# Kernel optimization log

Hardware: AMD Instinct MI355X
Metric: run time of the kernel (lower is better)

## Reference

```python
import math
import jax
import jax.numpy as jnp
from jax import lax
import numpy as np

D_MODEL = 1024
BATCH = 2
SEQ = 8192
DEPTH = 1

N_MEM = 256
HEAD_DIM = 64
NSA_HEADS = 8
NSA_KV_HEADS = 2
NSA_GROUP = NSA_HEADS // NSA_KV_HEADS
NSA_WIDTH = NSA_HEADS * HEAD_DIM
KV_WIDTH = NSA_KV_HEADS * HEAD_DIM
RWKV_HEADS = 8
RWKV_WIDTH = RWKV_HEADS * HEAD_DIM
MIX_WIDTH = NSA_WIDTH + RWKV_WIDTH
CMP_LEN = 32
CMP_STRIDE = 16
CMP_HIDDEN = 256
SEL_BLOCK = 64
SEL_TOP = 16
WINDOW = 512
Q_BLOCK = 128
DECAY_LORA = 64
AAA_LORA = 64
GATE_LORA = 128
N_BUCKETS = 32
MAX_DISTANCE = 2048
XATTN_HEADS = 4
XATTN_HEAD = D_MODEL // XATTN_HEADS
D_FF = -(-(8 * D_MODEL) // (3 * 256)) * 256
RMS_EPS = 1e-6
LNX_EPS = 64e-5
FORCE_SCORE = 1e4
NEG_SCORE = -1e9
NSA_SIZES = (NSA_WIDTH,) + (KV_WIDTH,) * 6 + (NSA_HEADS * 3,)
RWKV_SIZES = (RWKV_WIDTH,) * 3 + (DECAY_LORA, AAA_LORA, GATE_LORA)
NSA_COLS = sum(NSA_SIZES)
RWKV_COLS = sum(RWKV_SIZES)
IN_COLS = NSA_COLS + RWKV_COLS


def _split(z, sizes):
    return jnp.split(z, np.cumsum(sizes)[:-1].tolist(), axis=-1)


def rms_norm(x, g):
    x32 = x.astype(jnp.float32)
    y = x32 * lax.rsqrt(jnp.mean(x32 * x32, axis=-1, keepdims=True) + RMS_EPS)
    return (y * g.astype(jnp.float32)).astype(x.dtype)


def masked_softmax(s, mask):
    s = jnp.where(mask, s.astype(jnp.float32), -1e30)
    m = jnp.max(s, axis=-1, keepdims=True)
    e = jnp.where(mask, jnp.exp(s - m), 0.0)
    return e / jnp.maximum(jnp.sum(e, axis=-1, keepdims=True), 1e-30)


def t5_bucket(dist):
    n = jnp.maximum(dist, 0)
    max_exact = N_BUCKETS // 2
    nf = jnp.maximum(n, 1).astype(jnp.float32)
    large = max_exact + (jnp.log(nf / max_exact) / math.log(MAX_DISTANCE / max_exact)
                         * (N_BUCKETS - max_exact)).astype(jnp.int32)
    return jnp.where(n < max_exact, n, jnp.minimum(large, N_BUCKETS - 1))


def nsa_compress(kv, pe, w1, b1, w2):
    B, T = kv.shape[:2]
    n_cmp = (T - CMP_LEN) // CMP_STRIDE + 1
    idx = np.arange(n_cmp)[:, None] * CMP_STRIDE + np.arange(CMP_LEN)[None, :]
    blk = kv[:, idx] + pe[None, None, :, None, :]
    blk = jnp.transpose(blk, (0, 3, 1, 2, 4)).reshape(B, NSA_KV_HEADS, n_cmp, CMP_LEN * HEAD_DIM)
    return jax.nn.gelu(blk @ w1 + b1) @ w2


def nsa_attention(q, k_cmp, v_cmp, k_sel, v_sel, k_win, v_win, gate_logits, rel_bias,
                  pe_k, pe_v, ck_w1, ck_b1, ck_w2, cv_w1, cv_b1, cv_w2):
    B, T = q.shape[:2]
    Hkv, G, dh = NSA_KV_HEADS, NSA_GROUP, HEAD_DIM
    qh = (q.reshape(B, T, Hkv, G, dh) * (dh ** -0.5)).transpose(0, 2, 3, 1, 4)
    kvh = lambda a: a.reshape(B, T, Hkv, dh)
    Kc = nsa_compress(kvh(k_cmp), pe_k, ck_w1, ck_b1, ck_w2)
    Vc = nsa_compress(kvh(v_cmp), pe_v, cv_w1, cv_b1, cv_w2)
    n_cmp = Kc.shape[2]
    cmp_start = np.arange(n_cmp) * CMP_STRIDE
    cmp_end = cmp_start + CMP_LEN - 1
    n_sel = T // SEL_BLOCK
    n_top = min(SEL_TOP, n_sel)
    sel_start = np.arange(n_sel) * SEL_BLOCK
    overlap = jnp.asarray(((cmp_start[:, None] <= sel_start[None, :] + SEL_BLOCK - 1)
                           & (cmp_end[:, None] >= sel_start[None, :])).astype(np.float32))
    Ks = kvh(k_sel).reshape(B, n_sel, SEL_BLOCK, Hkv, dh).transpose(0, 3, 1, 2, 4)
    Vs = kvh(v_sel).reshape(B, n_sel, SEL_BLOCK, Hkv, dh).transpose(0, 3, 1, 2, 4)
    pad = ((0, 0), (0, 0), (WINDOW, 0), (0, 0))
    Kw = jnp.pad(kvh(k_win).transpose(0, 2, 1, 3), pad)
    Vw = jnp.pad(kvh(v_win).transpose(0, 2, 1, 3), pad)
    gates = jax.nn.sigmoid(gate_logits).reshape(B, T, Hkv, G, 3).transpose(0, 2, 3, 1, 4)
    table = rel_bias.T.reshape(Hkv, G, N_BUCKETS)
    bi = jnp.arange(B)[:, None, None, None]
    hi = jnp.arange(Hkv)[None, :, None, None]
    h6 = jnp.arange(Hkv)[None, :, None, None, None, None]
    g6 = jnp.arange(G)[None, None, :, None, None, None]
    blk_id = jnp.arange(n_sel)

    def query_block(qb):
        q0 = qb * Q_BLOCK
        qblk = lax.dynamic_slice_in_dim(qh, q0, Q_BLOCK, axis=3)
        t = q0 + jnp.arange(Q_BLOCK)
        dist_c = t[:, None] - cmp_end[None, :]
        s = jnp.einsum('bhgqd,bhcd->bhgqc', qblk, Kc).astype(jnp.float32) + table[:, :, t5_bucket(dist_c)]
        p_c = masked_softmax(s, dist_c >= 0)
        o_c = jnp.einsum('bhgqc,bhcd->bhgqd', p_c.astype(Vc.dtype), Vc)
        imp = jnp.einsum('bhgqc,cj->bhqj', p_c, overlap)
        cur = t // SEL_BLOCK
        forced = (blk_id[None] == 0) | (blk_id[None] == cur[:, None]) | (blk_id[None] == cur[:, None] - 1)
        valid = blk_id[None] * SEL_BLOCK <= t[:, None]
        score = jnp.where(valid, jnp.where(forced, FORCE_SCORE, imp), NEG_SCORE)
        _, idx = lax.top_k(score, n_top)
        kg = Ks[bi, hi, idx]
        vg = Vs[bi, hi, idx]
        kpos = idx[..., None] * SEL_BLOCK + jnp.arange(SEL_BLOCK)
        dist_s = t[None, None, :, None, None] - kpos
        bias_s = table[h6, g6, t5_bucket(dist_s)[:, :, None]]
        s = jnp.einsum('bhgqd,bhqnkd->bhgqnk', qblk, kg).astype(jnp.float32) + bias_s
        s = s.reshape(B, Hkv, G, Q_BLOCK, -1)
        mask_s = (dist_s >= 0)[:, :, None].reshape(B, Hkv, 1, Q_BLOCK, -1)
        p_s = masked_softmax(s, mask_s)
        o_s = jnp.einsum('bhgqm,bhqmd->bhgqd', p_s.astype(vg.dtype), vg.reshape(B, Hkv, Q_BLOCK, -1, dh))
        kw = lax.dynamic_slice_in_dim(Kw, q0, Q_BLOCK + WINDOW, axis=2)
        vw = lax.dynamic_slice_in_dim(Vw, q0, Q_BLOCK + WINDOW, axis=2)
        spos = q0 - WINDOW + jnp.arange(Q_BLOCK + WINDOW)
        dist_w = t[:, None] - spos[None, :]
        mask_w = (dist_w >= 0) & (dist_w < WINDOW) & (spos[None, :] >= 0)
        s = jnp.einsum('bhgqd,bhkd->bhgqk', qblk, kw).astype(jnp.float32) + table[:, :, t5_bucket(dist_w)]
        p_w = masked_softmax(s, mask_w)
        o_w = jnp.einsum('bhgqk,bhkd->bhgqd', p_w.astype(vw.dtype), vw)
        g = lax.dynamic_slice_in_dim(gates, q0, Q_BLOCK, axis=3)
        return g[..., 0:1] * o_c + g[..., 1:2] * o_s + g[..., 2:3] * o_w

    out = lax.map(query_block, jnp.arange(T // Q_BLOCK))
    return out.transpose(1, 0, 4, 2, 3, 5).reshape(B, T, NSA_WIDTH)


def rwkv7_time_mix(r, k, v, wd, ad, gd, w0, w_up, a0, a_up, g_up, k_k, k_a, r_k, lnx_w, lnx_b):
    B, T, _ = r.shape
    f32 = jnp.float32
    heads = lambda z: z.reshape(B, T, RWKV_HEADS, HEAD_DIM)
    w_log = -jax.nn.softplus(-(w0 + jnp.tanh(wd) @ w_up)) - 0.5
    decay = jnp.exp(-jnp.exp(w_log.astype(f32)))
    a = jax.nn.sigmoid(a0 + ad @ a_up)
    g = jax.nn.sigmoid(gd) @ g_up
    kk = heads(k * k_k).astype(f32)
    kk = kk * lax.rsqrt(jnp.maximum(jnp.sum(kk * kk, axis=-1, keepdims=True), 1e-24))
    k = k * (1 + (a - 1) * k_a)
    tm = lambda z: jnp.swapaxes(heads(z).astype(f32), 0, 1)
    xs = (tm(r), tm(decay), tm(k), tm(v), jnp.swapaxes(-kk, 0, 1),
          jnp.swapaxes(kk * heads(a).astype(f32), 0, 1))

    def step(S, inp):
        r_t, w_t, k_t, v_t, a_t, b_t = inp
        sa = jnp.einsum('bhvk,bhk->bhv', S, a_t)
        S = S * w_t[:, :, None, :] + sa[..., None] * b_t[:, :, None, :] + v_t[..., None] * k_t[:, :, None, :]
        return S, jnp.einsum('bhvk,bhk->bhv', S, r_t)

    S0 = jnp.zeros((B, RWKV_HEADS, HEAD_DIM, HEAD_DIM), f32)
    _, y = lax.scan(step, S0, xs)
    y = jnp.swapaxes(y, 0, 1)
    mean = jnp.mean(y, axis=-1, keepdims=True)
    var = jnp.mean(jnp.square(y - mean), axis=-1, keepdims=True)
    y = ((y - mean) * lax.rsqrt(var + LNX_EPS)).reshape(B, T, RWKV_WIDTH) * lnx_w + lnx_b
    bonus = jnp.sum(heads(r) * heads(k) * r_k, axis=-1, keepdims=True) * heads(v)
    y = (y + bonus.reshape(B, T, RWKV_WIDTH).astype(f32)) * g.astype(f32)
    return y.astype(r.dtype)


def memory_cross_attention(h, mem, w_q, w_kv, w_o):
    B, T, _ = h.shape
    M = mem.shape[1]
    q = (h @ w_q).reshape(B, T, XATTN_HEADS, XATTN_HEAD)
    kv = mem @ w_kv
    k = kv[..., :D_MODEL].reshape(B, M, XATTN_HEADS, XATTN_HEAD)
    v = kv[..., D_MODEL:].reshape(B, M, XATTN_HEADS, XATTN_HEAD)
    s = jnp.einsum('bthd,bmhd->bhtm', q, k).astype(jnp.float32) * (XATTN_HEAD ** -0.5)
    p = jax.nn.softmax(s, axis=-1)
    o = jnp.einsum('bhtm,bmhd->bthd', p.astype(v.dtype), v).reshape(B, T, D_MODEL)
    return o @ w_o


def hybrid_layer(x, mem, rel_bias, norm_mix_g, w_in, nsa_gate_b, cmp_pe_k, cmp_pe_v,
                 cmp_k_w1, cmp_k_b1, cmp_k_w2, cmp_v_w1, cmp_v_b1, cmp_v_w2,
                 rwkv_mu, rwkv_w0, rwkv_w_up, rwkv_a0, rwkv_a_up, rwkv_g_up,
                 rwkv_k_k, rwkv_k_a, rwkv_r_k, rwkv_lnx_w, rwkv_lnx_b, w_out,
                 norm_x_g, norm_mem_g, w_q_x, w_kv_x, w_o_x,
                 norm_ffn_g, w_gate, w_up, w_down):
    proj = rms_norm(x, norm_mix_g) @ w_in
    nsa_part = proj[..., :NSA_COLS]
    rw = proj[..., NSA_COLS:]
    rw_prev = jnp.pad(rw[:, :-1], ((0, 0), (1, 0), (0, 0)))
    rw = rw + (rw_prev - rw) * rwkv_mu
    q, kc, vc, ks, vs, kw, vw, gl = _split(nsa_part, NSA_SIZES)
    r, k, v, wd, ad, gd = _split(rw, RWKV_SIZES)
    o_nsa = nsa_attention(q, kc, vc, ks, vs, kw, vw, gl + nsa_gate_b, rel_bias,
                          cmp_pe_k, cmp_pe_v, cmp_k_w1, cmp_k_b1, cmp_k_w2, cmp_v_w1, cmp_v_b1, cmp_v_w2)
    o_rwkv = rwkv7_time_mix(r, k, v, wd, ad, gd, rwkv_w0, rwkv_w_up, rwkv_a0, rwkv_a_up, rwkv_g_up,
                            rwkv_k_k, rwkv_k_a, rwkv_r_k, rwkv_lnx_w, rwkv_lnx_b)
    x = x + jnp.concatenate([o_nsa, o_rwkv], axis=-1) @ w_out
    x = x + memory_cross_attention(rms_norm(x, norm_x_g), rms_norm(mem, norm_mem_g), w_q_x, w_kv_x, w_o_x)
    h = rms_norm(x, norm_ffn_g)
    return x + (jax.nn.silu(h @ w_gate) * (h @ w_up)) @ w_down


def setup_inputs(seed: int = 0) -> dict:
    key = jax.random.key(seed)
# ... rest of the reference not shown
```

## Files before the change

kernel.hip:

```cpp
#include <hip/hip_runtime.h>
#include <hip/hip_cooperative_groups.h>
#include <cstdio>
#include <cstdint>
namespace cg = cooperative_groups;

#define LAS __attribute__((address_space(3)))
#define GAS __attribute__((address_space(1)))
typedef unsigned short bf16_t;
typedef short bf16x8 __attribute__((ext_vector_type(8)));
typedef float f32x4 __attribute__((ext_vector_type(4)));
typedef float f32x2 __attribute__((ext_vector_type(2)));
typedef float f32x16 __attribute__((ext_vector_type(16)));
typedef unsigned u32x4 __attribute__((ext_vector_type(4)));
typedef unsigned u32x2 __attribute__((ext_vector_type(2)));

constexpr int NB = 2, T_ = 8192, M_ = NB * T_, D_ = 1024;
constexpr int NSA_COLS = 1304, RW_COLS = 1792, IN_COLS = 3096;
constexpr int PN_LD = 1536, PR_LD = 1792, NIN = 3328;
constexpr int DFF = 2816;
constexpr float RMS_EPS = 1e-6f;
constexpr float LOG2E = 1.4426950408889634f;
constexpr float QK_C = 0.125f * LOG2E;

constexpr size_t MiB = 1u << 20;
// ... 274 lines not shown
struct EpiGelu {
    static constexpr bool AFTER_DRAIN = false;
    bf16_t* O; const float* cb;
    __device__ __forceinline__ void operator()(const Acc& acc, const Unit& u, int wr, int wc, int fr, int fq) const {
        const int row0 = u.pm * BM + wr * 64 + fr, col0 = u.pn * BM + wc * 32 + 8 * fq;
#pragma unroll
        for (int ai = 0; ai < 2; ++ai)
#pragma unroll
            for (int m = 0; m < 4; ++m) { const int row = row0 + ai * HALF + m * 16;
#pragma unroll
                for (int bj = 0; bj < 2; ++bj) { const int c = col0 + bj * HALF; float o[8];
#pragma unroll
                    for (int i = 0; i < 8; ++i) { const float z = acc[ai][bj][m][i >> 2][i & 3] + cb[c + i];
                        const float t = 0.7978845608028654f * (z + 0.044715f * z * z * z);
                        const float th = 1.0f - 2.0f * __builtin_amdgcn_rcpf(1.0f + __expf(2.0f * t));
                        o[i] = 0.5f * z * (1.0f + th); }
                    u32x4 w; w.x = cvt_pk_bf16(o[0], o[1]); w.y = cvt_pk_bf16(o[2], o[3]); w.z = cvt_pk_bf16(o[4], o[5]); w.w = cvt_pk_bf16(o[6], o[7]);
                    *(u32x4*)(O + (size_t)row * 256 + c) = w; } }
    }
};

struct EpiRowScale {
    static constexpr bool AFTER_DRAIN = false;
    bf16_t* O; const float* SS; float qscale;
    __device__ __forceinline__ void operator()(const Acc& acc, const Unit& u, int wr, int wc, int fr, int fq) const {
        const int row0 = u.pm * BM + wr * 64 + fr, col0 = u.pn * BM + wc * 32 + 8 * fq;
#pragma unroll
        for (int ai = 0; ai < 2; ++ai)
#pragma unroll
            for (int m = 0; m < 4; ++m) { const int row = row0 + ai * HALF + m * 16; const float rs = row_rs(SS, row) * qscale;
#pragma unroll
                for (int bj = 0; bj < 2; ++bj) { const f32x4 v0 = acc[ai][bj][m][0] * rs, v1 = acc[ai][bj][m][1] * rs;
                    u32x4 w; w.x = cvt_pk_bf16(v0[0], v0[1]); w.y = cvt_pk_bf16(v0[2], v0[3]); w.z = cvt_pk_bf16(v1[0], v1[1]); w.w = cvt_pk_bf16(v1[2], v1[3]);
                    *(u32x4*)(O + (size_t)row * D_ + col0 + bj * HALF) = w; } }
    }
};
struct EpiFinalNorm {
    static constexpr bool AFTER_DRAIN = true;
    const bf16_t* baseb; const float* gin; float* out; const float* gain; float* xs; unsigned* cnt;
    __device__ __forceinline__ void fused(Acc& acc, const Unit& u, int wr, int wc, int fr, int fq, LAS unsigned char* lds, int wid, int lane) const {
        LAS float* P = (LAS float*)lds;
        LAS float* S = (LAS float*)(lds + 4096);
        const int row0 = u.pm * BM + wr * 64 + fr, col0 = u.pn * BM + wc * 32 + 8 * fq;
#pragma unroll
        for (int ai = 0; ai < 2; ++ai)
#pragma unroll
            for (int m = 0; m < 4; ++m) { const size_t off = (size_t)(row0 + ai * HALF + m * 16) * D_ + col0; float ss = 0.f;
#pragma unroll
                for (int bj = 0; bj < 2; ++bj) { f32x4 b0, b1; load_base8(nullptr, baseb, rcp4(*(const f32x4*)(gin + col0 + bj * HALF)), rcp4(*(const f32x4*)(gin + col0 + bj * HALF + 4)), true, off + bj * HALF, b0, b1);
                    const f32x4 x0 = b0 + acc[ai][bj][m][0], x1 = b1 + acc[ai][bj][m][1];
                    acc[ai][bj][m][0] = x0; acc[ai][bj][m][1] = x1;
                    ss += (x0[0] * x0[0] + x0[1] * x0[1]) + (x0[2] * x0[2] + x0[3] * x0[3]) + (x1[0] * x1[0] + x1[1] * x1[1]) + (x1[2] * x1[2] + x1[3] * x1[3]); }
                ss += __shfl_xor(ss, 16); ss += __shfl_xor(ss, 32);
                if (fq == 0) P[(ai * HALF + wr * 64 + m * 16 + fr) * 4 + wc] = ss; }
        asm volatile("s_waitcnt lgkmcnt(0)" ::: "memory"); __builtin_amdgcn_s_barrier(); asm volatile("" ::: "memory");
        const int row = wid * 32 + (lane & 31);
        if (lane < 32) { const f32x4 pp = *(const LAS f32x4*)(P + row * 4);
            __hip_atomic_store(xs + (size_t)(u.pm * BM + row) * 4 + u.pn, (pp[0] + pp[1]) + (pp[2] + pp[3]), __ATOMIC_RELAXED, __HIP_MEMORY_SCOPE_AGENT); }
        asm volatile("s_waitcnt vmcnt(0)" ::: "memory");
        if (lane == 0) __hip_atomic_fetch_add(cnt + 64 * u.pm, 1u, __ATOMIC_RELAXED, __HIP_MEMORY_SCOPE_AGENT);
        if (wid == 0) { unsigned sp = 0;
            while ((unsigned)__builtin_amdgcn_readfirstlane(__hip_atomic_load(cnt + 64 * u.pm, __ATOMIC_RELAXED, __HIP_MEMORY_SCOPE_AGENT)) < 32u) { __builtin_amdgcn_s_sleep(2); if (++sp > (1u << 22)) break; }
            __builtin_amdgcn_fence(__ATOMIC_ACQUIRE, "agent"); }
        asm volatile("s_waitcnt vmcnt(0) lgkmcnt(0)" ::: "memory"); __builtin_amdgcn_s_barrier(); asm volatile("" ::: "memory");
        if (lane < 32) { const float* sl = xs + (size_t)(u.pm * BM + row) * 4; float t = 0.f;
#pragma unroll
            for (int k = 0; k < 4; ++k) t += __hip_atomic_load(sl + k, __ATOMIC_RELAXED, __HIP_MEMORY_SCOPE_AGENT);
            S[row] = __builtin_amdgcn_rsqf(t * (1.0f / D_) + RMS_EPS); }
        asm volatile("s_waitcnt lgkmcnt(0)" ::: "memory"); __builtin_amdgcn_s_barrier(); asm volatile("" ::: "memory");
        f32x4 gv[2][2];
#pragma unroll
        for (int bj = 0; bj < 2; ++bj)
#pragma unroll
            for (int n = 0; n < 2; ++n) gv[bj][n] = *(const f32x4*)(gain + col0 + bj * HALF + 4 * n);
#pragma unroll
        for (int ai = 0; ai < 2; ++ai)
#pragma unroll
            for (int m = 0; m < 4; ++m) { const int r = ai * HALF + wr * 64 + m * 16 + fr; const float rs = S[r]; const size_t off = (size_t)(u.pm * BM + r) * D_ + col0;
#pragma unroll
                for (int bj = 0; bj < 2; ++bj) { *(f32x4*)(out + off + bj * HALF) = acc[ai][bj][m][0] * rs * gv[bj][0]; *(f32x4*)(out + off + bj * HALF + 4) = acc[ai][bj][m][1] * rs * gv[bj][1]; } }
    }
};
}

constexpr int NWAVES = 8, NTHREADS = NWAVES * 64;
constexpr int RING_BYTES = 131072, LDS_CTRL = 147456, LDS_BYTES = 151552;
constexpr int N_PHASES = 14;
constexpr int CL = 128, NC = T_ / CL;
constexpr int TS = 8;
constexpr float LNX_EPS = 64e-5f;
constexpr size_t OFF_W = 120 * MiB, OFF_G = 152 * MiB;
constexpr size_t OFF_R = 176 * MiB, OFF_V = 192 * MiB, OFF_KK = 208 * MiB, OFF_KP = 224 * MiB, OFF_B = 240 * MiB;
constexpr size_t OFF_LORA_A = 24 * MiB, OFF_Y = 40 * MiB, OFF_PT = 56 * MiB;

struct Args { const float* in[36]; float* out; unsigned char* ws; int ph_lo, ph_hi; };

struct Frame {
    LAS unsigned char* lds;
    int wave, G, blk;
};

__device__ __forceinline__ int dst_row(int mode, int row_off, int n) {
    if (mode == 0) return row_off + n;
    if (mode == 1) return n < NSA_COLS ? RW_COLS + n : n - NSA_COLS;
    if (mode == 2) return 256 * (n >> 7) + (n & 127);
    return 256 * (n >> 7) + 128 + (n & 127);
}
__device__ __forceinline__ void p0_transpose_item(const float* W, int K, int N, bf16_t* WT, int ldt, int mode, int row_off, LAS float* scr, int item, int lane) {
    const int nblk = (N + 31) / 32, kb = item / nblk, nb = item % nblk, k0 = 64 * kb, n0 = 32 * nb;
    const int nq = n0 + 4 * (lane & 7); f32x4 ld[8];
#pragma unroll
    for (int i = 0; i < 8; ++i) ld[i] = nq < N ? *(const f32x4*)(W + (size_t)(k0 + 8 * i + (lane >> 3)) * N + nq) : (f32x4){0.f, 0.f, 0.f, 0.f};
#pragma unroll
    for (int i = 0; i < 8; ++i) { LAS float* d = scr + (8 * i + (lane >> 3)) * 33 + 4 * (lane & 7); d[0] = ld[i][0]; d[1] = ld[i][1]; d[2] = ld[i][2]; d[3] = ld[i][3]; }
    asm volatile("s_waitcnt lgkmcnt(0)" ::: "memory");
    const int c = lane & 7;
#pragma unroll
    for (int j = 0; j < 4; ++j) { const int n = (lane >> 3) + 8 * j; const LAS float* s = scr + (8 * c) * 33 + n;
        u32x4 o; o.x = pk2(s[0 * 33], s[1 * 33]); o.y = pk2(s[2 * 33], s[3 * 33]); o.z = pk2(s[4 * 33], s[5 * 33]); o.w = pk2(s[6 * 33], s[7 * 33]);
        if (n0 + n < N) *(u32x4*)(WT + (size_t)dst_row(mode, row_off, n0 + n) * ldt + k0 + 8 * c) = o; }
    asm volatile("s_waitcnt lgkmcnt(0)" ::: "memory");
}
__device__ __forceinline__ void rms_row_to_bf16(const float* xrow, const float* gain, bf16_t* orow, int lane) {
    const f32x4* xr = (const f32x4*)xrow + lane; f32x4 v[4]; float s = 0.f;
#pragma unroll
    for (int j = 0; j < 4; ++j) { v[j] = xr[64 * j]; s += (v[j][0] * v[j][0] + v[j][1] * v[j][1]) + (v[j][2] * v[j][2] + v[j][3] * v[j][3]); }
    const float rs = __builtin_amdgcn_rsqf(wave_sum(s) * (1.0f / D_) + RMS_EPS);
#pragma unroll
    for (int j = 0; j < 4; ++j) { const f32x4 g4 = *((const f32x4*)gain + lane + 64 * j); const f32x4 y = v[j] * rs * g4;
        u32x2 w; w.x = pk2(y[0], y[1]); w.y = pk2(y[2], y[3]); *((u32x2*)orow + lane + 64 * j) = w; }
}
__device__ __forceinline__ void unpack8(const u32x4 w, float* f) {
#pragma unroll
    for (int i = 0; i < 4; ++i) { f[2 * i] = __builtin_bit_cast(float, w[i] << 16); f[2 * i + 1] = __builtin_bit_cast(float, w[i] & 0xffff0000u); }
}
__device__ __forceinline__ u32x4 pack8(const float* f) { u32x4 w; w.x = pk2(f[0], f[1]); w.y = pk2(f[2], f[3]); w.z = pk2(f[4], f[5]); w.w = pk2(f[6], f[7]); return w; }

constexpr int RC_PITCH = 144, RC_SLOT = 9216, RC_GROUP = 8 * RC_SLOT;
__device__ __forceinline__ bf16x8 frag_nat(const LAS unsigned char* m, int kb, int col0, int lane) {
    const LAS unsigned char* p = m + (kb + 8 * (lane >> 5) + ((lane & 15) >> 2)) * RC_PITCH + (col0 + 16 * ((lane >> 4) & 1) + 4 * (lane & 3)) * 2;
    const s16x4 lo = vtr(p), hh = vtr(p + 4 * RC_PITCH);
    return (bf16x8){lo[0], lo[1], lo[2], lo[3], hh[0], hh[1], hh[2], hh[3]};
}
__device__ __forceinline__ bf16x8 frag_dir(const LAS unsigned char* m, int row0, int kb, int lane) {
    return *(const LAS bf16x8*)(m + (row0 + (lane & 31)) * RC_PITCH + (kb + 8 * (lane >> 5)) * 2);
}
template <bool TA, bool TB>
__device__ __forceinline__ f32x16 rc_mm(const LAS unsigned char* A, const LAS unsigned char* B, int i0, int j0, f32x16 acc, int lane) {
#pragma unroll
    for (int ks = 0; ks < 4; ++ks) { const bf16x8 a = TA ? frag_nat(A, 16 * ks, i0, lane) : frag_dir(A, i0, 16 * ks, lane), b = TB ? frag_nat(B, 16 * ks, j0, lane) : frag_dir(B, j0, 16 * ks, lane);
        acc = __builtin_amdgcn_mfma_f32_32x32x16_bf16(a, b, acc, 0, 0, 0); }
    return acc;
}
__device__ __forceinline__ void rc_store(LAS unsigned char* m, int i0, int j0, const f32x16& acc, int lane) {
    const int r32 = lane & 31, hi = lane >> 5;
#pragma unroll
    for (int r = 0; r < 16; ++r) *(LAS bf16_t*)(m + (i0 + crow(r, hi)) * RC_PITCH + (j0 + r32) * 2) = (bf16_t)f2bf(acc[r]);
}
#define RC_BAR() asm volatile("s_waitcnt lgkmcnt(0)\n\ts_barrier" ::: "memory")

__device__ __forceinline__ void rwkv_chunk(Frame& F, unsigned char* ws) {
    const float* LW = (const float*)(ws + OFF_W);
    const bf16_t* R = (const bf16_t*)(ws + OFF_R); const bf16_t* V = (const bf16_t*)(ws + OFF_V); const bf16_t* KK = (const bf16_t*)(ws + OFF_KK);
    const bf16_t* KP = (const bf16_t*)(ws + OFF_KP); const bf16_t* Bv = (const bf16_t*)(ws + OFF_B);
    bf16_t* Y = (bf16_t*)(ws + OFF_Y); bf16_t* PT = (bf16_t*)(ws + OFF_PT); float* SUM = (float*)(ws + OFF_SUM);
    const int lane = lane_id(), wave = F.wave, r32 = lane & 31, hi = lane >> 5;
    const int grp = wave >> 2, tw = wave & 3, i0 = (tw >> 1) * 32, j0 = (tw & 1) * 32, gtid = tw * 64 + lane;
    LAS unsigned char* gb = F.lds + grp * RC_GROUP;
#define SLOT(i) (gb + (i) * RC_SLOT)
    LAS float* gCl = (LAS float*)(F.lds + LDS_CTRL) + grp * 64;
    LAS float* clf = (LAS float*)SLOT(4);
    for (int hq = 0; hq < 4; ++hq) {
        const int hc = 4 * F.blk + hq, bh = hc / NC, c = hc % NC, h = bh & 7;
        const size_t m0 = (size_t)(bh >> 3) * T_ + (size_t)c * CL + 64 * grp;
        RC_BAR();
#pragma unroll
        for (int i = 0; i < 4; ++i) { const int t = (gtid >> 4) + 16 * i, c4 = (gtid & 15) * 4; *(LAS f32x4*)(clf + t * 64 + c4) = *(const f32x4*)(LW + (m0 + t) * 512 + h * 64 + c4); }
        RC_BAR();
        if (tw == 0) { float cv[64];
#pragma unroll
            for (int t = 0; t < 64; ++t) cv[t] = clf[t * 64 + lane];
#pragma unroll
            for (int t = 1; t < 64; ++t) cv[t] += cv[t - 1];
#pragma unroll
            for (int t = 0; t < 64; ++t) clf[t * 64 + lane] = cv[t];
            gCl[lane] = __expf(cv[63]); }
        RC_BAR();
        { const int t = gtid >> 2, c0 = (gtid & 3) * 16; const size_t go = (m0 + t) * 512 + h * 64 + c0;
#pragma unroll
          for (int hf = 0; hf < 2; ++hf) { const int cc = c0 + 8 * hf;
              float fk[8], fb[8], fp[8], fr[8]; unpack8(*(const u32x4*)(KK + go + 8 * hf), fk); unpack8(*(const u32x4*)(Bv + go + 8 * hf), fb); unpack8(*(const u32x4*)(KP + go + 8 * hf), fp); unpack8(*(const u32x4*)(R + go + 8 * hf), fr);
              float oa[8], ob[8], ok[8], orr[8];
#pragma unroll
              for (int e = 0; e < 8; ++e) { const float cl = clf[t * 64 + cc + e], clm = t ? clf[(t - 1) * 64 + cc + e] : 0.f;
                  const float ep = __expf(cl), en = __builtin_amdgcn_rcpf(ep);
                  oa[e] = -fk[e] * __expf(clm); ob[e] = fb[e] * en; ok[e] = fp[e] * en; orr[e] = fr[e] * ep; }
              *(LAS u32x4*)(SLOT(0) + t * RC_PITCH + cc * 2) = pack8(oa); *(LAS u32x4*)(SLOT(1) + t * RC_PITCH + cc * 2) = pack8(ob);
              *(LAS u32x4*)(SLOT(2) + t * RC_PITCH + cc * 2) = pack8(ok); *(LAS u32x4*)(SLOT(3) + t * RC_PITCH + cc * 2) = pack8(orr); } }
        RC_BAR();
        f32x16 Tacc;
        { f32x16 lab = rc_mm<false, false>(SLOT(1), SLOT(0), i0, j0, (f32x16){}, lane), lka = rc_mm<false, false>(SLOT(2), SLOT(0), i0, j0, (f32x16){}, lane);
#pragma unroll
          for (int r = 0; r < 16; ++r) { const int sI = i0 + crow(r, hi), tJ = j0 + r32; const bool keep = sI < tJ; lab[r] = keep ? lab[r] : 0.f; lka[r] = keep ? lka[r] : 0.f; Tacc[r] = lab[r] + (sI == tJ ? 1.f : 0.f); }
          rc_store(SLOT(4), i0, j0, lab, lane); rc_store(SLOT(5), i0, j0, lka, lane); rc_store(SLOT(6), i0, j0, Tacc, lane); }
        RC_BAR();
#pragma unroll 1
        for (int itn = 0; itn < 5; ++itn) {
            LAS unsigned char* Pc = (itn & 1) ? SLOT(7) : SLOT(4); LAS unsigned char* Pn = (itn & 1) ? SLOT(4) : SLOT(7);
            { const f32x16 pn = rc_mm<false, true>(Pc, Pc, i0, j0, (f32x16){}, lane); rc_store(Pn, i0, j0, pn, lane); }
            RC_BAR();
            Tacc = rc_mm<false, true>(SLOT(6), Pn, i0, j0, Tacc, lane);
            RC_BAR();
            rc_store(SLOT(6), i0, j0, Tacc, lane);
        }
        { const int t = gtid >> 2, c0 = (gtid & 3) * 16; const size_t go = (m0 + t) * 512 + h * 64 + c0;
          *(LAS u32x4*)(SLOT(7) + t * RC_PITCH + c0 * 2) = *(const u32x4*)(V + go); *(LAS u32x4*)(SLOT(7) + t * RC_PITCH + c0 * 2 + 16) = *(const u32x4*)(V + go + 8); }
        RC_BAR();
        { const f32x16 z = rc_mm<true, true>(SLOT(5), SLOT(7), i0, j0, (f32x16){}, lane); rc_store(SLOT(4), i0, j0, z, lane); }
        RC_BAR();
        { const f32x16 a2 = rc_mm<true, true>(SLOT(6), SLOT(0), i0, j0, (f32x16){}, lane); rc_store(SLOT(5), i0, j0, a2, lane); }
        RC_BAR();
        { const f32x16 w1 = rc_mm<true, true>(SLOT(6), SLOT(4), i0, j0, (f32x16){}, lane); rc_store(SLOT(0), i0, j0, w1, lane); }
        RC_BAR();
        { f32x16 mb = rc_mm<false, false>(SLOT(1), SLOT(3), i0, j0, (f32x16){}, lane), mk = rc_mm<false, false>(SLOT(2), SLOT(3), i0, j0, (f32x16){}, lane);
#pragma unroll
          for (int r = 0; r < 16; ++r) { const bool keep = (i0 + crow(r, hi)) <= (j0 + r32); mb[r] = keep ? mb[r] : 0.f; mk[r] = keep ? mk[r] : 0.f; }
          rc_store(SLOT(4), i0, j0, mb, lane); rc_store(SLOT(6), i0, j0, mk, lane); }
        RC_BAR();
        f32x16 qm = rc_mm<true, true>(SLOT(4), SLOT(5), i0, j0, (f32x16){}, lane);
        f32x16 yl = rc_mm<true, true>(SLOT(6), SLOT(7), i0, j0, rc_mm<true, true>(SLOT(4), SLOT(0), i0, j0, (f32x16){}, lane), lane);
        f32x16 gg = rc_mm<true, true>(SLOT(5), SLOT(1), i0, j0, (f32x16){}, lane);
        f32x16 hh = rc_mm<true, true>(SLOT(7), SLOT(2), i0, j0, rc_mm<true, true>(SLOT(0), SLOT(1), i0, j0, (f32x16){}, lane), lane);
        { const float gc = gCl[j0 + r32];
#pragma unroll
          for (int r = 0; r < 16; ++r) { const int iI = i0 + crow(r, hi), jJ = j0 + r32;
              qm[r] += bf2f(*(const LAS bf16_t*)(SLOT(3) + iI * RC_PITCH + jJ * 2));
              gg[r] = (gg[r] + (iI == jJ ? 1.f : 0.f)) * gc; hh[r] *= gc; } }
        RC_BAR();
        { LAS float* f32m = (LAS float*)(F.lds + (grp ? 34816 : 0));
#pragma unroll
          for (int r = 0; r < 16; ++r) { const int iI = i0 + crow(r, hi), jJ = j0 + r32; f32m[iI * 68 + jJ] = gg[r]; f32m[4352 + iI * 68 + jJ] = hh[r]; }
          if (grp == 0) { rc_store(F.lds + 73728, i0, j0, gg, lane); rc_store(F.lds + 82944, i0, j0, hh, lane);
#pragma unroll
              for (int r = 0; r < 16; ++r) { const size_t o = (m0 + i0 + crow(r, hi)) * 512 + h * 64 + j0 + r32; PT[o] = (bf16_t)f2bf(qm[r]); Y[o] = (bf16_t)f2bf(yl[r]); } }
          else rc_store(F.lds + 92160, i0, j0, qm, lane); }
        RC_BAR();
        if (grp == 1) {
            const f32x16 q2 = rc_mm<false, false>(F.lds + 92160, F.lds + 73728, i0, j0, (f32x16){}, lane);
            yl = rc_mm<false, false>(F.lds + 92160, F.lds + 82944, i0, j0, yl, lane);
#pragma unroll
            for (int r = 0; r < 16; ++r) { const size_t o = (m0 + i0 + crow(r, hi)) * 512 + h * 64 + j0 + r32; PT[o] = (bf16_t)f2bf(q2[r]); Y[o] = (bf16_t)f2bf(yl[r]); }
        }
        {
            const LAS float* Am = (const LAS float*)(F.lds + (grp ? 17408 : 0)); const LAS float* Bm = (const LAS float*)(F.lds + 34816); const LAS float* Hb = (const LAS float*)(F.lds + 52224);
            const int iR = gtid >> 2, jq = (gtid & 3) * 16;
            float acc[16];
#pragma unroll
            for (int e = 0; e < 16; ++e) acc[e] = grp ? Hb[iR * 68 + jq + e] : 0.f;
#pragma unroll 4
            for (int k = 0; k < 64; ++k) { const float a = Am[iR * 68 + k];
#pragma unroll
                for (int q4 = 0; q4 < 4; ++q4) { const f32x4 b4 = *(const LAS f32x4*)(Bm + k * 68 + jq + 4 * q4); acc[4 * q4] += a * b4[0]; acc[4 * q4 + 1] += a * b4[1]; acc[4 * q4 + 2] += a * b4[2]; acc[4 * q4 + 3] += a * b4[3]; } }
            float* dst = SUM + (size_t)hc * 8192 + (grp ? 0 : 4096) + iR * 64 + jq;
#pragma unroll
            for (int q4 = 0; q4 < 4; ++q4) *(f32x4*)(dst + 4 * q4) = (f32x4){acc[4 * q4], acc[4 * q4 + 1], acc[4 * q4 + 2], acc[4 * q4 + 3]};
        }
    }
    RC_BAR();
#undef SLOT
}
#undef RC_BAR

__device__ __forceinline__ void rwkv_combine(Frame& F, unsigned char* ws, int bh) {
    float* SUM = (float*)(ws + OFF_SUM);
    LAS float* Sl = (LAS float*)F.lds;
    LAS float* Pl = (LAS float*)(F.lds + 20480);
    const int tid = F.wave * 64 + lane_id(), v = tid >> 3, kq = tid & 7;
    float cur[8];
#pragma unroll
    for (int i = 0; i < 8; ++i) cur[i] = 0.f;
    for (int c = 0; c < NC; ++c) {
        const size_t hc = (size_t)bh * NC + c;
        const float* pc = SUM + (hc * 2 + 1) * 4096 + tid * 8;
        *(LAS f32x4*)(Pl + tid * 8) = *(const f32x4*)pc; *(LAS f32x4*)(Pl + tid * 8 + 4) = *(const f32x4*)(pc + 4);
#pragma unroll
        for (int i = 0; i < 8; ++i) Sl[v * 65 + 8 * kq + i] = cur[i];
        float* se = SUM + (hc * 2) * 4096 + v * 64 + 8 * kq;
        const f32x4 e0 = *(const f32x4*)se, e1 = *(const f32x4*)(se + 4);
        *(f32x4*)se = (f32x4){cur[0], cur[1], cur[2], cur[3]}; *(f32x4*)(se + 4) = (f32x4){cur[4], cur[5], cur[6], cur[7]};
        __syncthreads();
        float acc[8] = {e0[0], e0[1], e0[2], e0[3], e1[0], e1[1], e1[2], e1[3]};
#pragma unroll 8
        for (int j = 0; j < 64; ++j) { const float s = Sl[v * 65 + j]; const f32x4 p0 = *(const LAS f32x4*)(Pl + j * 64 + 8 * kq), p1 = *(const LAS f32x4*)(Pl + j * 64 + 8 * kq + 4);
            acc[0] += s * p0[0]; acc[1] += s * p0[1]; acc[2] += s * p0[2]; acc[3] += s * p0[3]; acc[4] += s * p1[0]; acc[5] += s * p1[1]; acc[6] += s * p1[2]; acc[7] += s * p1[3]; }
        __syncthreads();
#pragma unroll
        for (int i = 0; i < 8; ++i) cur[i] = acc[i];
    }
}
__device__ __forceinline__ void rwkv_fixup_task(unsigned char* ws, const float* lnx_w, const float* lnx_b, const float* r_k, int hc, int tl, int lane) {
    const bf16_t* R = (const bf16_t*)(ws + OFF_R); const bf16_t* V = (const bf16_t*)(ws + OFF_V); const bf16_t* KP = (const bf16_t*)(ws + OFF_KP);
    const bf16_t* G = (const bf16_t*)(ws + OFF_G); const bf16_t* Y = (const bf16_t*)(ws + OFF_Y); const bf16_t* PT = (const bf16_t*)(ws + OFF_PT);
    const float* S = (const float*)(ws + OFF_SUM) + (size_t)hc * 8192; bf16_t* MIX = (bf16_t*)(ws + OFF_PNSA);
    const int r32 = lane & 31, hi = lane >> 5, bh = hc / NC, c = hc % NC, h = bh & 7;
    const size_t m = (size_t)(bh >> 3) * T_ + (size_t)c * CL + 32 * tl + r32;
    const size_t row = m * 512 + h * 64;
    f32x16 acc[2]; acc[0] = (f32x16){}; acc[1] = (f32x16){};
#pragma unroll
    for (int ks = 0; ks < 4; ++ks) {
        const bf16x8 bfrag = *(const bf16x8*)(PT + row + 16 * ks + 8 * hi);
#pragma unroll
        for (int vt = 0; vt < 2; ++vt) { const float* sp = S + (size_t)(32 * vt + r32) * 64 + 16 * ks + 8 * hi; const f32x4 s0 = *(const f32x4*)sp, s1 = *(const f32x4*)(sp + 4);
            u32x4 w; w.x = pk2(s0[0], s0[1]); w.y = pk2(s0[2], s0[3]); w.z = pk2(s1[0], s1[1]); w.w = pk2(s1[2], s1[3]);
            acc[vt] = __builtin_amdgcn_mfma_f32_32x32x16_bf16(__builtin_bit_cast(bf16x8, w), bfrag, acc[vt], 0, 0, 0); }
    }
    float y[32], s1 = 0.f, rkdot = 0.f;
#pragma unroll
    for (int gq = 0; gq < 8; ++gq) { const int vo = 32 * (gq >> 2) + 8 * (gq & 3) + 4 * hi;
        if (gq == 4) __builtin_amdgcn_sched_barrier(0);
        const u32x2 yw = *(const u32x2*)(Y + row + vo), rw = *(const u32x2*)(R + row + vo), kw = *(const u32x2*)(KP + row + vo); const f32x4 rk4 = *(const f32x4*)(r_k + h * 64 + vo);
#pragma unroll
        for (int j = 0; j < 4; ++j) { const unsigned yu = j < 2 ? yw.x : yw.y, ru = j < 2 ? rw.x : rw.y, ku = j < 2 ? kw.x : kw.y;
            const float yl = __builtin_bit_cast(float, (j & 1) ? (yu & 0xffff0000u) : (yu << 16)), rf = __builtin_bit_cast(float, (j & 1) ? (ru & 0xffff0000u) : (ru << 16)), kf = __builtin_bit_cast(float, (j & 1) ? (ku & 0xffff0000u) : (ku << 16));
            const float yy = acc[gq >> 2][4 * (gq & 3) + j] + yl; y[4 * gq + j] = yy; s1 += yy; rkdot += rf * kf * rk4[j]; } }
    s1 += __shfl_xor(s1, 32); rkdot += __shfl_xor(rkdot, 32);
    const float mean = s1 * (1.0f / 64.0f); float s2 = 0.f;
#pragma unroll
    for (int i = 0; i < 32; ++i) { y[i] -= mean; s2 += y[i] * y[i]; }
    s2 += __shfl_xor(s2, 32);
    const float rstd = __builtin_amdgcn_rsqf(s2 * (1.0f / 64.0f) + LNX_EPS);
#pragma unroll
    for (int gq = 0; gq < 8; ++gq) { const int vo = 32 * (gq >> 2) + 8 * (gq & 3) + 4 * hi;
        const u32x2 vw = *(const u32x2*)(V + row + vo), gw_ = *(const u32x2*)(G + row + vo); const f32x4 lw4 = *(const f32x4*)(lnx_w + h * 64 + vo), lb4 = *(const f32x4*)(lnx_b + h * 64 + vo);
        float o4[4];
#pragma unroll
        for (int j = 0; j < 4; ++j) { const unsigned vu = j < 2 ? vw.x : vw.y, gu = j < 2 ? gw_.x : gw_.y;
            const float vf = __builtin_bit_cast(float, (j & 1) ? (vu & 0xffff0000u) : (vu << 16)), gf = __builtin_bit_cast(float, (j & 1) ? (gu & 0xffff0000u) : (gu << 16));
            o4[j] = (y[4 * gq + j] * rstd * lw4[j] + lb4[j] + rkdot * vf) * gf; }
        u32x2 w; w.x = pk2(o4[0], o4[1]); w.y = pk2(o4[2], o4[3]);
        *(u32x2*)(MIX + m * PN_LD + 512 + h * 64 + vo) = w; }
}

__device__ __forceinline__ bf16x8 v_frag(const LAS unsigned char* vbase, int VP, int kb, int dcol0, int lane) {
    const int hi = lane >> 5;
    const LAS unsigned char* p = vbase + (kb + 4 * hi + ((lane & 15) >> 2)) * VP + (dcol0 + 16 * ((lane >> 4) & 1) + 4 * (lane & 3)) * 2;
    const s16x4 lo = vtr(p), hh = vtr(p + 8 * VP);
    return (bf16x8){lo[0], lo[1], lo[2], lo[3], hh[0], hh[1], hh[2], hh[3]};
}
typedef __bf16 bf16x2_t __attribute__((ext_vector_type(2)));
__device__ __forceinline__ unsigned cvtpk(float lo, float hi) { const f32x2 v = {lo, hi}; return __builtin_bit_cast(unsigned, __builtin_convertvector(v, bf16x2_t)); }
__device__ __forceinline__ bf16x8 p_frag(const f32x16& p, int s) {
    u32x4 w; w.x = cvtpk(p[8 * s + 0], p[8 * s + 1]); w.y = cvtpk(p[8 * s + 2], p[8 * s + 3]); w.z = cvtpk(p[8 * s + 4], p[8 * s + 5]); w.w = cvtpk(p[8 * s + 6], p[8 * s + 7]);
    return __builtin_bit_cast(bf16x8, w);
}
__device__ __forceinline__ float max16(const f32x16& p) { float m = p[0];
#pragma unroll
    for (int r = 1; r < 16; ++r) m = fmaxf(m, p[r]);
    return m; }
__device__ __forceinline__ float sum16(const f32x16& p) { float a = 0.f;
#pragma unroll
    for (int r = 0; r < 16; ++r) a += p[r];
    return a; }

constexpr int XK_PITCH = 528, XV_PITCH = 144;
__device__ __forceinline__ void xattn_unit(Frame& F, const bf16_t* Q2, const bf16_t* KVX, bf16_t* XO, int b, int h4, int qt) {
    const int lane = lane_id(), wave = F.wave, tid = wave * 64 + lane, r32 = lane & 31, hi = lane >> 5;
    LAS unsigned char* kl = F.lds;
// ... 768 lines not shown
```

Baseline: 1.181 ms.

## Block-triangular inverse in RWKV chunk: invert diagonal blocks, combine off-diagonal once

Replaces the five-iteration full 64x64 Neumann/doubling inverse of the strictly-lower-triangular matrix with block-wise inversion. Waves 0 and 3 each run four doubling steps on their 32x32 diagonal block using half-K MFMAs, without barriers. Wave 1 then forms the off-diagonal block from the two diagonal inverses in two small products. It also splits the 64-step cumsum into two 32-step halves with a carry to cut register pressure, and adds asm barriers that stop the compiler hoisting values. This removes most of the per-iteration barriers and the redundant MFMA work on zero blocks, but leaves three of four waves idle during the diagonal phase.

```diff
diff --git a/kernel.hip b/kernel.hip
--- a/kernel.hip
+++ b/kernel.hip
@@ -450,6 +450,13 @@
         acc = __builtin_amdgcn_mfma_f32_32x32x16_bf16(a, b, acc, 0, 0, 0); }
     return acc;
 }
+template <bool TA, bool TB>
+__device__ __forceinline__ f32x16 rc_mm_k(const LAS unsigned char* A, const LAS unsigned char* B, int i0, int j0, int ks0, f32x16 acc, int lane) {
+#pragma unroll
+    for (int kk = 0; kk < 2; ++kk) { const int ks = ks0 + kk; const bf16x8 a = TA ? frag_nat(A, 16 * ks, i0, lane) : frag_dir(A, i0, 16 * ks, lane), b = TB ? frag_nat(B, 16 * ks, j0, lane) : frag_dir(B, j0, 16 * ks, lane);
+        acc = __builtin_amdgcn_mfma_f32_32x32x16_bf16(a, b, acc, 0, 0, 0); }
+    return acc;
+}
 __device__ __forceinline__ void rc_store(LAS unsigned char* m, int i0, int j0, const f32x16& acc, int lane) {
     const int r32 = lane & 31, hi = lane >> 5;
 #pragma unroll
@@ -462,27 +469,35 @@
     const bf16_t* R = (const bf16_t*)(ws + OFF_R); const bf16_t* V = (const bf16_t*)(ws + OFF_V); const bf16_t* KK = (const bf16_t*)(ws + OFF_KK);
     const bf16_t* KP = (const bf16_t*)(ws + OFF_KP); const bf16_t* Bv = (const bf16_t*)(ws + OFF_B);
     bf16_t* Y = (bf16_t*)(ws + OFF_Y); bf16_t* PT = (bf16_t*)(ws + OFF_PT); float* SUM = (float*)(ws + OFF_SUM);
-    const int lane = lane_id(), wave = F.wave, r32 = lane & 31, hi = lane >> 5;
-    const int grp = wave >> 2, tw = wave & 3, i0 = (tw >> 1) * 32, j0 = (tw & 1) * 32, gtid = tw * 64 + lane;
-    LAS unsigned char* gb = F.lds + grp * RC_GROUP;
+    const int lane0 = lane_id(), wave = F.wave;
+    const int grp = wave >> 2, tw = wave & 3, i0 = (tw >> 1) * 32, j0 = (tw & 1) * 32;
+    int wv_ = wave; asm volatile("" : "+v"(wv_));
+    LAS unsigned char* gb = F.lds + (wv_ >> 2) * RC_GROUP;
 #define SLOT(i) (gb + (i) * RC_SLOT)
     LAS float* gCl = (LAS float*)(F.lds + LDS_CTRL) + grp * 64;
     LAS float* clf = (LAS float*)SLOT(4);
     for (int hq = 0; hq < 4; ++hq) {
+        int lane = lane0; asm volatile("" : "+v"(lane));
+        const int r32 = lane & 31, hi = lane >> 5, gtid = tw * 64 + lane;
         const int hc = 4 * F.blk + hq, bh = hc / NC, c = hc % NC, h = bh & 7;
         const size_t m0 = (size_t)(bh >> 3) * T_ + (size_t)c * CL + 64 * grp;
         RC_BAR();
 #pragma unroll
         for (int i = 0; i < 4; ++i) { const int t = (gtid >> 4) + 16 * i, c4 = (gtid & 15) * 4; *(LAS f32x4*)(clf + t * 64 + c4) = *(const f32x4*)(LW + (m0 + t) * 512 + h * 64 + c4); }
         RC_BAR();
-        if (tw == 0) { float cv[64];
-#pragma unroll
-            for (int t = 0; t < 64; ++t) cv[t] = clf[t * 64 + lane];
-#pragma unroll
-            for (int t = 1; t < 64; ++t) cv[t] += cv[t - 1];
-#pragma unroll
-            for (int t = 0; t < 64; ++t) clf[t * 64 + lane] = cv[t];
-            gCl[lane] = __expf(cv[63]); }
+        if (tw == 0) { float carry = 0.f;
+#pragma unroll 1
+            for (int hb = 0; hb < 64; hb += 32) { float cv[32];
+#pragma unroll
+                for (int t = 0; t < 32; ++t) cv[t] = clf[(hb + t) * 64 + lane];
+                cv[0] += carry;
+#pragma unroll
+                for (int t = 1; t < 32; ++t) cv[t] += cv[t - 1];
+#pragma unroll
+                for (int t = 0; t < 32; ++t) clf[(hb + t) * 64 + lane] = cv[t];
+                carry = cv[31]; }
+            int z_ = 0; asm volatile("" : "+v"(z_));
+            ((LAS float*)(F.lds + LDS_CTRL + z_) + grp * 64)[lane] = __expf(carry); }
         RC_BAR();
         { const int t = gtid >> 2, c0 = (gtid & 3) * 16; const size_t go = (m0 + t) * 512 + h * 64 + c0;
 #pragma unroll
@@ -502,15 +517,19 @@
           for (int r = 0; r < 16; ++r) { const int sI = i0 + crow(r, hi), tJ = j0 + r32; const bool keep = sI < tJ; lab[r] = keep ? lab[r] : 0.f; lka[r] = keep ? lka[r] : 0.f; Tacc[r] = lab[r] + (sI == tJ ? 1.f : 0.f); }
           rc_store(SLOT(4), i0, j0, lab, lane); rc_store(SLOT(5), i0, j0, lka, lane); rc_store(SLOT(6), i0, j0, Tacc, lane); }
         RC_BAR();
-#pragma unroll 1
-        for (int itn = 0; itn < 5; ++itn) {
-            LAS unsigned char* Pc = (itn & 1) ? SLOT(7) : SLOT(4); LAS unsigned char* Pn = (itn & 1) ? SLOT(4) : SLOT(7);
-            { const f32x16 pn = rc_mm<false, true>(Pc, Pc, i0, j0, (f32x16){}, lane); rc_store(Pn, i0, j0, pn, lane); }
-            RC_BAR();
-            Tacc = rc_mm<false, true>(SLOT(6), Pn, i0, j0, Tacc, lane);
-            RC_BAR();
-            rc_store(SLOT(6), i0, j0, Tacc, lane);
+#define RC_DIAG(D) do { _Pragma("unroll 1") for (int itn = 0; itn < 4; ++itn) { \
+                LAS unsigned char* Pc = (itn & 1) ? SLOT(7) : SLOT(4); LAS unsigned char* Pn = (itn & 1) ? SLOT(4) : SLOT(7); \
+                { const f32x16 pn = rc_mm_k<false, true>(Pc, Pc, (D), (D), (D) / 16, (f32x16){}, lane); rc_store(Pn, (D), (D), pn, lane); } \
+                Tacc = rc_mm_k<false, true>(SLOT(6), Pn, (D), (D), (D) / 16, Tacc, lane); \
+                rc_store(SLOT(6), (D), (D), Tacc, lane); } } while (0)
+        if (tw == 0) RC_DIAG(0); else if (tw == 3) RC_DIAG(32);
+#undef RC_DIAG
+        RC_BAR();
+        if (tw == 1) {
+            { const f32x16 xq = rc_mm_k<false, true>(SLOT(4), SLOT(6), 0, 32, 2, (f32x16){}, lane); rc_store(SLOT(7), 0, 32, xq, lane); }
+            { const f32x16 t01 = rc_mm_k<false, true>(SLOT(6), SLOT(7), 0, 32, 0, (f32x16){}, lane); rc_store(SLOT(6), 0, 32, t01, lane); }
         }
+        RC_BAR();
         { const int t = gtid >> 2, c0 = (gtid & 3) * 16; const size_t go = (m0 + t) * 512 + h * 64 + c0;
           *(LAS u32x4*)(SLOT(7) + t * RC_PITCH + c0 * 2) = *(const u32x4*)(V + go); *(LAS u32x4*)(SLOT(7) + t * RC_PITCH + c0 * 2 + 16) = *(const u32x4*)(V + go + 8); }
         RC_BAR();
```

New measurement: 1.160 ms. About the same (-1.8%).
